# Performance work log

Measured on AMD Instinct MI355X. Metric: run time of the kernel, lower is better.

Reference implementation:

```python
import math
import jax, jax.numpy as jnp
from jax import lax

D_MODEL = 2048
BATCH = 2
SEQ = 4096
DEPTH = 2
DEC_BATCH = 8
DEC_SEQ = 4
PAST_LEN = 16384

N_EVEN = (DEPTH + 1) // 2
N_ODD = DEPTH // 2
A_DK = 128
A_DV = 128
A_HEADS = (5 * D_MODEL // 8) // A_DK
A_WIDTH = A_HEADS * A_DK
A_CONV = 4
A_CHUNK = 64
B_CONFIGS = ((128, 1), (512, 4), (2048, 16))
B_NGROUPS = len(B_CONFIGS)
B_HD = 64
B_HPG = (D_MODEL - A_WIDTH) // (B_NGROUPS * B_HD)
B_WIDTH = B_NGROUPS * B_HPG * B_HD
B_QBLOCK = 128
B_SCALE = B_HD ** -0.5
C_WIDTH = D_MODEL
C_CONV = 3
FFN_DIM = 5632
N_MOD = 9
EPS = 1e-6
IN0_DIM = 4 * A_WIDTH + 2 * A_HEADS + 3 * B_WIDTH
MIX0_DIM = A_WIDTH + B_WIDTH


def rms_norm(x, gain):
    xf = x.astype(jnp.float32)
    xf = xf * lax.rsqrt(jnp.mean(xf * xf, axis=-1, keepdims=True) + EPS)
    return xf.astype(x.dtype) * gain


def l2_normalize(x):
    xf = x.astype(jnp.float32)
    return xf * lax.rsqrt(jnp.sum(xf * xf, axis=-1, keepdims=True) + EPS)


def modulate(h, shift, scale):
    return h * (1.0 + scale[:, None, :]) + shift[:, None, :]


def swiglu(h, w_up, w_down):
    g, u = jnp.split(h @ w_up, 2, axis=-1)
    return (jax.nn.silu(g) * u) @ w_down


def causal_dwconv(x, buf, w):
    width = w.shape[0]
    L = x.shape[1]
    xp = jnp.concatenate([buf, x], axis=1)
    y = xp[:, 0:L] * w[0]
    for j in range(1, width):
        y = y + xp[:, j:j + L] * w[j]
    return y, xp[:, L:]


def gated_delta_chunked(q, k, v, g, beta, S0, chunk):
    f32 = jnp.float32
    bsz, L, H, K = q.shape
    V = v.shape[-1]
    n = L // chunk

    def blk(t):
        t = t.astype(f32).reshape((bsz, n, chunk, H) + t.shape[3:])
        return jnp.moveaxis(t, (1, 3), (0, 2))

    qc, kc, vc, gc, bc = blk(q), blk(k), blk(v), blk(g), blk(beta)
    gam = jnp.cumsum(gc, axis=-1)
    idx = jnp.arange(chunk)
    causal = idx[:, None] >= idx[None, :]
    strict = idx[:, None] > idx[None, :]
    diff = gam[..., :, None] - gam[..., None, :]
    decay = jnp.where(causal, jnp.exp(jnp.where(causal, diff, 0.0)), 0.0)
    kk = jnp.einsum('nbhik,nbhjk->nbhij', kc, kc)
    tri = jnp.where(strict, bc[..., :, None] * kk * decay, 0.0) + jnp.eye(chunk, dtype=f32)
    rhs = jnp.concatenate([vc * bc[..., None], kc * (bc * jnp.exp(gam))[..., None]], axis=-1)
    sol = lax.linalg.triangular_solve(tri, rhs, left_side=True, lower=True, unit_diagonal=True)
    u_val, w_key = sol[..., :V], sol[..., V:]
    qk = jnp.einsum('nbhik,nbhjk->nbhij', qc, kc) * decay
    q_dec = qc * jnp.exp(gam)[..., None]
    k_dec = kc * jnp.exp(gam[..., -1:] - gam)[..., None]
    g_tot = jnp.exp(gam[..., -1])

    def step(S, xs):
        u_i, w_i, qk_i, qd_i, kd_i, gt_i = xs
        u = u_i - jnp.einsum('bhck,bhkv->bhcv', w_i, S)
        o = jnp.einsum('bhck,bhkv->bhcv', qd_i, S) + jnp.einsum('bhij,bhjv->bhiv', qk_i, u)
        S = S * gt_i[..., None, None] + jnp.einsum('bhck,bhcv->bhkv', kd_i, u)
        return S, o

    S_fin, o = lax.scan(step, S0.astype(f32), (u_val, w_key, qk, q_dec, k_dec, g_tot))
    o = jnp.moveaxis(o, (0, 2), (1, 3)).reshape(bsz, L, H, V)
    return o, S_fin


def dilated_swa(q, k, v, kv_pasts, pos0):
    bsz, L = q.shape[:2]
    qb = math.gcd(L, B_QBLOCK)
    starts = jnp.arange(0, L, qb)
    outs, lses, new_kv = [], [], []
    for g, (win, dil) in enumerate(B_CONFIGS):
        qg = q[:, :, g]
        kv_new = jnp.stack([k[:, :, g], v[:, :, g]], axis=2)
        kv_past = kv_pasts[g]
        n_past = kv_past.shape[1]
        pad = jnp.zeros((bsz, win - n_past) + kv_new.shape[2:], kv_new.dtype)
        kv_full = jnp.concatenate([pad, kv_past, kv_new], axis=1)
        n_keys = win // dil + 1
        qi = jnp.arange(qb)[:, None]
        mi = jnp.arange(n_keys)[None, :]
        loc = win + qi - dil * mi

        def block(i0):
            kv_blk = lax.dynamic_slice_in_dim(kv_full, i0, win + qb, axis=1)
            kv_sel = kv_blk[:, loc]
            q_blk = lax.dynamic_slice_in_dim(qg, i0, qb, axis=1)
            s = jnp.einsum('bqhd,bqmhd->bhqm', q_blk, kv_sel[:, :, :, 0]).astype(jnp.float32) * B_SCALE
            valid = (pos0 + i0 + qi - dil * mi) >= 0
            s = jnp.where(valid, s, -jnp.inf)
            smax = jnp.max(s, axis=-1, keepdims=True)
            p = jnp.exp(s - smax)
            den = jnp.sum(p, axis=-1, keepdims=True)
            o = jnp.einsum('bhqm,bqmhd->bqhd', (p / den).astype(qg.dtype), kv_sel[:, :, :, 1])
            return o, (smax + jnp.log(den))[..., 0]

        o, lse = lax.map(block, starts)
        outs.append(jnp.moveaxis(o, 0, 1).reshape(bsz, L, B_HPG, B_HD))
        lses.append(jnp.transpose(lse, (1, 0, 3, 2)).reshape(bsz, L, B_HPG))
        keep = n_past if n_past > 0 else min(win, L)
        new_kv.append(jnp.concatenate([kv_past, kv_new], axis=1)[:, -keep:])
    alpha = jax.nn.softmax(jnp.stack(lses, axis=0), axis=0)
    y = jnp.concatenate([outs[g] * alpha[g][..., None].astype(outs[g].dtype) for g in range(B_NGROUPS)], axis=2)
    return y.reshape(bsz, L, B_WIDTH), new_kv


def even_mixer(h, pos0, S0, conv_buf, kv_pasts, w_in, conv_w, a_log, dt_bias, onorm, w_out):
    bsz, L, _ = h.shape
    proj = h @ w_in
    qkv_a, z_a, a_a, b_a, qkv_b = jnp.split(
        proj, [3 * A_WIDTH, 4 * A_WIDTH, 4 * A_WIDTH + A_HEADS, 4 * A_WIDTH + 2 * A_HEADS], axis=-1)
    qkv_a, new_conv = causal_dwconv(qkv_a, conv_buf, conv_w)
    qkv_a = jax.nn.silu(qkv_a).reshape(bsz, L, 3, A_HEADS, A_DK)
    q_a = l2_normalize(qkv_a[:, :, 0]) * (A_DK ** -0.5)
    k_a = l2_normalize(qkv_a[:, :, 1])
    v_a = qkv_a[:, :, 2]
    beta = jax.nn.sigmoid(b_a.astype(jnp.float32))
    g_log = -jnp.exp(a_log.astype(jnp.float32)) * jax.nn.softplus(a_a.astype(jnp.float32) + dt_bias.astype(jnp.float32))
    o_a, S_new = gated_delta_chunked(q_a, k_a, v_a, g_log, beta, S0, math.gcd(L, A_CHUNK))
    o_a = rms_norm(o_a.astype(h.dtype), onorm) * jax.nn.silu(z_a.reshape(bsz, L, A_HEADS, A_DV))
    qkv_b = qkv_b.reshape(bsz, L, 3, B_NGROUPS, B_HPG, B_HD)
    o_b, new_kv = dilated_swa(qkv_b[:, :, 0], qkv_b[:, :, 1], qkv_b[:, :, 2], kv_pasts, pos0)
    mix = jnp.concatenate([o_a.reshape(bsz, L, A_WIDTH), o_b], axis=-1) @ w_out
    return mix, S_new.astype(S0.dtype), new_conv, new_kv


def short_conv_mixer(h, conv_buf, w_in, conv_w, w_out):
    bg, cg, xt = jnp.split(h @ w_in, 3, axis=-1)
    y, new_buf = causal_dwconv(cg * xt, conv_buf, conv_w)
    return (bg * y) @ w_out, new_buf


def trunk(x, c, pos0, st_S, st_conv, st_kv, st_sc, p):
    new_S, new_conv, new_sc = [], [], []
    new_kv = [[] for _ in range(B_NGROUPS)]
    for l in range(DEPTH):
        mod = jax.nn.silu(c) @ p['ada_w'][l] + p['ada_b'][l]
        sh1, sc1, g1, sh2, sc2, g2, sh3, sc3, g3 = jnp.split(mod, N_MOD, axis=-1)
        h = modulate(rms_norm(x, p['ln_ffn1'][l]), sh1, sc1)
        x = x + 0.5 * g1[:, None, :] * swiglu(h, p['ffn_w_up'][l, 0], p['ffn_w_down'][l, 0])
        h = modulate(rms_norm(x, p['ln_mix'][l]), sh2, sc2)
        if l % 2 == 0:
            e = l // 2
            mix, S_e, conv_e, kv_e = even_mixer(
                h, pos0, st_S[e], st_conv[e], [kv[e] for kv in st_kv],
                p['w_in0'][e], p['gdn_conv_w'][e], p['gdn_a_log'][e], p['gdn_dt_bias'][e],
                p['gdn_onorm'][e], p['w_out0'][e])
            new_S.append(S_e)
            new_conv.append(conv_e)
            for gi in range(B_NGROUPS):
                new_kv[gi].append(kv_e[gi])
        else:
            o = l // 2
            mix, sc_o = short_conv_mixer(h, st_sc[o], p['sc_w_in'][o], p['sc_conv_w'][o], p['sc_w_out'][o])
            new_sc.append(sc_o)
        x = x + g2[:, None, :] * mix
        h = modulate(rms_norm(x, p['ln_ffn2'][l]), sh3, sc3)
        x = x + 0.5 * g3[:, None, :] * swiglu(h, p['ffn_w_up'][l, 1], p['ffn_w_down'][l, 1])
    y = rms_norm(x, p['ln_final'])
    return (y, jnp.stack(new_S), jnp.stack(new_conv), jnp.stack(new_kv[0]), jnp.stack(new_kv[1]),
            jnp.stack(new_kv[2]), jnp.stack(new_sc))


def setup_inputs(seed: int = 0) -> dict:
    key = jax.random.key(seed)
    ks = iter(jax.random.split(key, 40))
    f32 = jnp.float32

    def nrm(shape, scale):
        return jax.random.normal(next(ks), shape, f32) * scale

    D = D_MODEL
    dt = jnp.exp(jax.random.uniform(next(ks), (N_EVEN, A_HEADS), f32, math.log(1e-3), math.log(1e-1)))
    return {
        'x_prompt': nrm((BATCH, SEQ, D), 1.0),
        'x_sample': nrm((DEC_BATCH, DEC_SEQ, D), 1.0),
        'c_prompt': nrm((BATCH, D), 1.0),
        'c_sample': nrm((DEC_BATCH, D), 1.0),
        'state_gdn_S': nrm((N_EVEN, DEC_BATCH, A_HEADS, A_DK, A_DV), 0.5),
        'state_gdn_conv': nrm((N_EVEN, DEC_BATCH, A_CONV - 1, 3 * A_WIDTH), 1.0),
        'cache_swa_kv_g0': nrm((N_EVEN, DEC_BATCH, min(B_CONFIGS[0][0], PAST_LEN), 2, B_HPG, B_HD), 1.0),
        'cache_swa_kv_g1': nrm((N_EVEN, DEC_BATCH, min(B_CONFIGS[1][0], PAST_LEN), 2, B_HPG, B_HD), 1.0),
        'cache_swa_kv_g2': nrm((N_EVEN, DEC_BATCH, min(B_CONFIGS[2][0], PAST_LEN), 2, B_HPG, B_HD), 1.0),
        'state_sconv': nrm((N_ODD, DEC_BATCH, C_CONV - 1, C_WIDTH), 1.0),
        'ada_w': nrm((DEPTH, D, N_MOD * D), D ** -0.5),
        'ada_b': nrm((DEPTH, N_MOD * D), 0.02),
        'ln_ffn1': 1.0 + nrm((DEPTH, D), 0.05),
        'ln_mix': 1.0 + nrm((DEPTH, D), 0.05),
        'ln_ffn2': 1.0 + nrm((DEPTH, D), 0.05),
        'ln_final': 1.0 + nrm((D,), 0.05),
        'ffn_w_up': nrm((DEPTH, 2, D, 2 * FFN_DIM), D ** -0.5),
        'ffn_w_down': nrm((DEPTH, 2, FFN_DIM, D), FFN_DIM ** -0.5),
        'w_in0': nrm((N_EVEN, D, IN0_DIM), D ** -0.5),
        'gdn_conv_w': nrm((N_EVEN, A_CONV, 3 * A_WIDTH), A_CONV ** -0.5),
        'gdn_a_log': jnp.log(jax.random.uniform(next(ks), (N_EVEN, A_HEADS), f32, 1.0, 16.0)),
        'gdn_dt_bias': dt + jnp.log(-jnp.expm1(-dt)),
        'gdn_onorm': 1.0 + nrm((N_EVEN, A_DV), 0.05),
        'w_out0': nrm((N_EVEN, MIX0_DIM, D), MIX0_DIM ** -0.5),
        'sc_w_in': nrm((N_ODD, D, 3 * C_WIDTH), D ** -0.5),
        'sc_conv_w': nrm((N_ODD, C_CONV, C_WIDTH), C_CONV ** -0.5),
        'sc_w_out': nrm((N_ODD, C_WIDTH, D), C_WIDTH ** -0.5),
    }
# ... rest of the reference not shown
```

## Files before the change

kernel.hip:

```cpp
#include <hip/hip_runtime.h>
#include <cstdio>
#include <cstdint>

#ifndef MK_N_LAUNCHES
#define MK_N_LAUNCHES 1
#endif

namespace pg8 {
#define PG8_LAS __attribute__((address_space(3)))
typedef unsigned short bf16_t;
typedef short bf16x8 __attribute__((ext_vector_type(8)));
typedef float f32x4 __attribute__((ext_vector_type(4)));
typedef unsigned u32x4 __attribute__((ext_vector_type(4)));
constexpr int BM = 256, BK = 64, HALF = 128, HTB = HALF * BK * 2, STAGE_BYTES = 8 * HTB, NXCD = 8, WGM = 8;

__host__ __device__ __forceinline__ int lds_byte(int r, int c) { const int st = (r >> 4) * 2 + (c >> 5), rr = r & 15, cc = c & 31, ob = rr * 64 + cc * 2; return st * 1024 + (ob ^ (((ob >> 9) & 1) << 5)); }
__host__ __device__ __forceinline__ void stage_rc(int b, int& R, int& C) { const int st = b / 1024, sb = b % 1024, swz = sb ^ (((sb >> 9) & 1) << 5); R = (st >> 1) * 16 + swz / 64; C = (st & 1) * 32 + (swz % 64) / 2; }
__host__ __device__ __forceinline__ int perm32(int rho) { const int n = rho >> 4, i = rho & 15; return 8 * (i >> 2) + 4 * n + (i & 3); }

struct Unit { int pm, pn; };
struct Gemm { const bf16_t* A; const bf16_t* Bt; int M, N, K; };

struct StaticOrder {
    int nM, nN, nwg, G, c;
// ... 316 lines not shown
    if ((++_sp & 255u) == 0u) { if (xb_ld(&(bar)[XB_TMO])) break; if (_sp > XB_SPIN_CAP) { atomicAdd(&(bar)[XB_TMO], 1u); break; } } } } while (0)

struct XcdBarrier {
    unsigned* bar; unsigned x;
    volatile LAS unsigned* st;
};
__device__ __forceinline__ XcdBarrier xcd_barrier_post(unsigned* bar, volatile LAS unsigned* st) {
    XcdBarrier b; b.bar = bar; b.x = xb_xcc_id(); b.st = st;
    if (threadIdx.x == 0) (void)xb_add(&bar[XB_XCNT(b.x)], 1u);
    return b;
}
__device__ __forceinline__ void xcd_barrier_complete(unsigned* bar, unsigned x, unsigned& nloc, unsigned& nx) {
    const unsigned G = gridDim.x * gridDim.y * gridDim.z;
    unsigned sum, cnt, mine, sp = 0u;
    for (;;) {
        sum = 0u; cnt = 0u; mine = 0u;
#pragma unroll
        for (unsigned j = 0; j < 16; ++j) { const unsigned c = xb_ld(&bar[XB_XCNT(j)]); sum += c; cnt += (c > 0u) ? 1u : 0u; mine = (j == x) ? c : mine; }
        if (sum == G) break;
        __builtin_amdgcn_s_sleep(1);
        if ((++sp & 255u) == 0u) { if (xb_ld(&bar[XB_TMO])) break; if (sp > XB_SPIN_CAP) { atomicAdd(&bar[XB_TMO], 1u); break; } }
    }
    nloc = mine > 0u ? mine : 1u; nx = cnt > 0u ? cnt : 1u;
}
__device__ __forceinline__ void xcd_barrier(const XcdBarrier& b) {
    asm volatile("s_waitcnt vmcnt(0)" ::: "memory");
    __syncthreads();
    if (threadIdx.x == 0) {
        unsigned* bar = b.bar;
        __builtin_amdgcn_s_waitcnt(0);
        unsigned nloc = b.st[0], nx = b.st[1];
        if (nloc == 0u) { xcd_barrier_complete(bar, b.x, nloc, nx); b.st[0] = nloc; b.st[1] = nx; }
        const unsigned old = xb_add(&bar[XB_XSUB(b.x)], 1u);
        const unsigned gen = old / nloc;
        if (old + 1u == (gen + 1u) * nloc) {
            __builtin_amdgcn_fence(__ATOMIC_RELEASE, "agent");
            asm volatile("s_waitcnt vmcnt(0)" ::: "memory");
            const unsigned og = xb_add(&bar[XB_TOP], 1u);
            const unsigned tg = og / nx;
            if (og + 1u == (tg + 1u) * nx) xb_add(&bar[XB_TOPGEN], 1u);
            else XB_SPIN(xb_ld(&bar[XB_TOPGEN]) == tg, bar);
            __builtin_amdgcn_fence(__ATOMIC_ACQUIRE, "agent");
            xb_add(&bar[XB_XGEN(b.x)], 1u);
            asm volatile("s_waitcnt vmcnt(0)" ::: "memory");
        } else {
            XB_SPIN(xb_ld(&bar[XB_XGEN(b.x)]) == gen, bar);
            __builtin_amdgcn_fence(__ATOMIC_ACQUIRE, "agent");
            asm volatile("s_waitcnt vmcnt(0)" ::: "memory");
        }
    }
    __syncthreads();
}

struct Args { const float* in[27]; float* out; unsigned char* ws; int ph_lo, ph_hi; };
struct Frame {
    LAS unsigned char* lds;
    volatile LAS unsigned* MISC;
    gu32* ctl;
    int tid, lane, wave;
    int vcu, G;
    float* out;
    unsigned char* ws;
};

__device__ __forceinline__ float wave_sum(float v) {
#pragma unroll
    for (int o = 1; o < 64; o <<= 1) v += __shfl_xor(v, o);
    return v;
}
__device__ __forceinline__ float wave_max(float v) {
#pragma unroll
    for (int o = 1; o < 64; o <<= 1) v = fmaxf(v, __shfl_xor(v, o));
    return v;
}

__device__ __forceinline__ int src_col(int kind, int rr) {
    if (kind == 0) return rr;
    if (kind == 1) { const int t = rr >> 8, cc = rr & 255; return cc < 128 ? t * 128 + cc : FF + t * 128 + (cc - 128); }
    if (kind == 2) { if (rr < 5120) return rr; if (rr < 7424) return rr + 20; if (rr < 7444) return rr - 7424 + 5120; return -1; }
    if (rr < 2048) return rr;
    { const int q = rr - 2048, t = q >> 8, cc = q & 255; return cc < 128 ? 2048 + t * 128 + cc : 4096 + t * 128 + (cc - 128); }
}
__device__ __forceinline__ void p0_conv_task(const float* W, int K, int N, bf16* WT, int kind, int task, int nblk, int lane) {
    const int kb = task / nblk, nb = task % nblk, rr0 = 256 * nb + 4 * lane;
    const int sc = src_col(kind, rr0);
    const float* src = W + (size_t)(64 * kb) * N + (sc >= 0 ? sc : 0);
    bf16* dst = WT + (size_t)rr0 * K + 64 * kb;
#pragma unroll 2
    for (int ks = 0; ks < 8; ++ks) {
        f32x4 v[8];
#pragma unroll
        for (int j = 0; j < 8; ++j) v[j] = sc >= 0 ? *(const f32x4*)(src + (size_t)(8 * ks + j) * N) : (f32x4){0.f, 0.f, 0.f, 0.f};
#pragma unroll
        for (int e = 0; e < 4; ++e) { v4u o; o.x = pk2(v[0][e], v[1][e]); o.y = pk2(v[2][e], v[3][e]); o.z = pk2(v[4][e], v[5][e]); o.w = pk2(v[6][e], v[7][e]);
            *(GAS v4u*)(dst + (size_t)e * K + 8 * ks) = o; }
    }
}
__device__ __forceinline__ void p0_weights(Frame& F, const Args& args) {
    const int gw = F.vcu * NWAVES + F.wave, NGW = F.G * NWAVES;
    constexpr int I_UP = (D / 64) * (NUP / 256), I_DN = (FF / 64) * (D / 256), I_IN0 = (D / 64) * (IN0P / 256), I_O = (D / 64) * (D / 256), I_IN1 = (D / 64) * (IN1 / 256);
    constexpr int NITEMS = 4 * I_UP + 4 * I_DN + I_IN0 + I_O + I_IN1 + I_O;
    for (int it = gw; it < NITEMS; it += NGW) {
        int r = it;
        if (r < 4 * I_UP) { const int w = r / I_UP; r -= w * I_UP;
            p0_conv_task((args.in[16]) + (size_t)w * D * NUP, D, NUP, (bf16*)(F.ws + WS_WUP + w * WUP_STRIDE), 1, r, NUP / 256, F.lane); continue; }
        r -= 4 * I_UP;
        if (r < 4 * I_DN) { const int w = r / I_DN; r -= w * I_DN;
            p0_conv_task((args.in[17]) + (size_t)w * FF * D, FF, D, (bf16*)(F.ws + WS_WDN + w * WDN_STRIDE), 0, r, D / 256, F.lane); continue; }
        r -= 4 * I_DN;
        if (r < I_IN0) { p0_conv_task((args.in[18]), D, IN0, (bf16*)(F.ws + WS_WIN0), 2, r, IN0P / 256, F.lane); continue; }
        r -= I_IN0;
        if (r < I_O) { p0_conv_task((args.in[23]), D, D, (bf16*)(F.ws + WS_WOUT0), 0, r, D / 256, F.lane); continue; }
        r -= I_O;
        if (r < I_IN1) { p0_conv_task((args.in[24]), D, IN1, (bf16*)(F.ws + WS_WIN1), 3, r, IN1 / 256, F.lane); continue; }
        r -= I_IN1;
        p0_conv_task((args.in[26]), D, D, (bf16*)(F.ws + WS_WOUT1), 0, r, D / 256, F.lane);
    }
}
__device__ __forceinline__ void p0_mod(Frame& F, const Args& args) {
    LAS float* SC = (LAS float*)(F.lds + RING_OFF);
    LAS float* RED = (LAS float*)(F.lds + RING_OFF + 81920);
    __syncthreads();
    for (int i = F.tid; i < NSEQ * D; i += NWAVES * 64) { const int s = i / D, k = i % D; const float c = s < NBP ? (args.in[2])[s * D + k] : (args.in[3])[(s - NBP) * D + k];
        SC[k * NSEQ + s] = c / (1.0f + __expf(-c)); }
    __syncthreads();
    for (int slab = F.vcu; slab < 256; slab += F.G) {
        const int l = slab >> 7, n0 = (slab & 127) * 144;
        float acc[NSEQ][4];
#pragma unroll
        for (int s = 0; s < NSEQ; ++s) { acc[s][0] = 0.f; acc[s][1] = 0.f; acc[s][2] = 0.f; acc[s][3] = 0.f; }
        if (F.lane < 36) {
            const float* wp = (args.in[10]) + ((size_t)l * D + F.wave * 256) * NMOD + n0 + 4 * F.lane;
            const LAS float* sp = SC + (F.wave * 256) * NSEQ;
#pragma unroll 8
            for (int k = 0; k < 256; ++k) { const f32x4 w = *(const f32x4*)(wp + (size_t)k * NMOD);
#pragma unroll
                for (int s = 0; s < NSEQ; ++s) { const float c = sp[k * NSEQ + s]; acc[s][0] += c * w[0]; acc[s][1] += c * w[1]; acc[s][2] += c * w[2]; acc[s][3] += c * w[3]; } }
#pragma unroll
            for (int s = 0; s < NSEQ; ++s)
#pragma unroll
                for (int j = 0; j < 4; ++j) RED[(F.wave * NSEQ + s) * 144 + 4 * F.lane + j] = acc[s][j];
        }
        __syncthreads();
        for (int i = F.tid; i < NSEQ * 144; i += NWAVES * 64) { const int s = i / 144, j = i % 144; float v = (args.in[11])[l * NMOD + n0 + j];
#pragma unroll
            for (int w = 0; w < 8; ++w) v += RED[(w * NSEQ + s) * 144 + j];
            ((float*)(F.ws + WS_MOD))[((size_t)l * NSEQ + s) * NMOD + n0 + j] = v; }
        __syncthreads();
    }
}

__device__ __forceinline__ void norm_phase(Frame& F, const Args& args, const float* gain, const float* shift, const float* scale, bool first) {
    const int gw = F.vcu * NWAVES + F.wave, NGW = F.G * NWAVES;
    for (int m = gw; m < MP; m += NGW) {
        GAS v4u* o16 = (GAS v4u*)(((bf16*)(F.ws + WS_H)) + (size_t)m * D);
        if (m >= MV) {
#pragma unroll
            for (int j = 0; j < 4; ++j) o16[64 * j + F.lane] = (v4u){0u, 0u, 0u, 0u};
            continue; }
        const float* src = first ? (m < MPROMPT ? (args.in[0]) + (size_t)m * D : (args.in[1]) + (size_t)(m - MPROMPT) * D) : ((float*)(F.ws + WS_X)) + (size_t)m * D;
        const int seq = pg8::seq_of_row(m);
        f32x4 v[4][2]; float ss = 0.f;
#pragma unroll
        for (int j = 0; j < 4; ++j)
#pragma unroll
            for (int h = 0; h < 2; ++h) { v[j][h] = *(const f32x4*)(src + 512 * j + 8 * F.lane + 4 * h); ss += (v[j][h].x * v[j][h].x + v[j][h].y * v[j][h].y) + (v[j][h].z * v[j][h].z + v[j][h].w * v[j][h].w); }
        if (first) {
#pragma unroll
            for (int j = 0; j < 4; ++j)
#pragma unroll
                for (int h = 0; h < 2; ++h) *(f32x4*)(((float*)(F.ws + WS_X)) + (size_t)m * D + 512 * j + 8 * F.lane + 4 * h) = v[j][h]; }
        const float rstd = 1.0f / sqrtf(wave_sum(ss) * (1.0f / D) + EPS);
        const float* shp = shift + (size_t)seq * NMOD; const float* scp = scale + (size_t)seq * NMOD;
#pragma unroll
        for (int j = 0; j < 4; ++j) { float r[8];
#pragma unroll
            for (int h = 0; h < 2; ++h) { const int e = 512 * j + 8 * F.lane + 4 * h; const f32x4 g = *(const f32x4*)(gain + e), sh = *(const f32x4*)(shp + e), sc = *(const f32x4*)(scp + e);
                const f32x4 y = (v[j][h] * rstd) * g * (sc + 1.0f) + sh; r[4 * h + 0] = y.x; r[4 * h + 1] = y.y; r[4 * h + 2] = y.z; r[4 * h + 3] = y.w; }
            v4u o; o.x = pk2(r[0], r[1]); o.y = pk2(r[2], r[3]); o.z = pk2(r[4], r[5]); o.w = pk2(r[6], r[7]);
            o16[64 * j + F.lane] = o; }
    }
}
__device__ __forceinline__ void final_norm_phase(Frame& F, const Args& args) {
    const int gw = F.vcu * NWAVES + F.wave, NGW = F.G * NWAVES;
    for (int m = gw; m < MV; m += NGW) {
        const float* src = ((float*)(F.ws + WS_X)) + (size_t)m * D; float* dst = F.out + O_YP + (size_t)m * D;
        f32x4 v[8]; float ss = 0.f;
#pragma unroll
        for (int j = 0; j < 8; ++j) { v[j] = *(const f32x4*)(src + 256 * j + 4 * F.lane); ss += (v[j].x * v[j].x + v[j].y * v[j].y) + (v[j].z * v[j].z + v[j].w * v[j].w); }
        const float rstd = 1.0f / sqrtf(wave_sum(ss) * (1.0f / D) + EPS);
#pragma unroll
        for (int j = 0; j < 8; ++j) { const f32x4 g = *(const f32x4*)((args.in[15]) + 256 * j + 4 * F.lane); *(f32x4*)(dst + 256 * j + 4 * F.lane) = (v[j] * rstd) * g; }
    }
}

__device__ __forceinline__ float softplus_f(float x) { return x > 20.f ? x : log1pf(__expf(x)); }
__device__ __forceinline__ void gdn_prep(Frame& F, const Args& args) {
    const int gw = F.vcu * NWAVES + F.wave, NGW = F.G * NWAVES;
    for (int id = gw; id < MV * AH; id += NGW) {
        const int m = id / AH, h = id % AH;
// ... 517 lines not shown
        if (s < NBP) F.out[O_PSC + (size_t)(s * 2 + j) * D + c] = bf2f(P[(size_t)(s * SEQ + SEQ - 2 + j) * D + c]);
        else { const int sb = s - NBP; F.out[O_SSC + (size_t)(sb * 2 + j) * D + c] = bf2f(P[(size_t)(MPROMPT + sb * LSMP + 2 + j) * D + c]); } }
}


template <int MODE, int KSPLIT, int NSB>
__device__ __forceinline__ void skinny_phase(Frame& F, const bf16* Abase, const bf16* Bt, const int K, const int ntasks, const float* gate, const float scale) {
    static_assert(KSPLIT == 1 || MODE == 1, "only the residual epilogue accumulates");
    LAS float* T = (LAS float*)(F.lds + RING_OFF);
    const int r = F.lane & 31, h = F.lane >> 5, kw = K / (8 * KSPLIT), ns = kw >> 4;
    unsigned char* ws = F.ws;
    for (int tk_ = F.G - 1 - (int)blockIdx.x; tk_ < ntasks * KSPLIT; tk_ += F.G) {
        const int tsk = tk_ / KSPLIT, kq = tk_ % KSPLIT;
        int row0, row1;
        if (MODE == 0) { row0 = 256 * (tsk >> 2) + 32 * (tsk & 3); row1 = row0 + 128; }
        else if (MODE == 3 && tsk >= 32) { const int j = tsk - 32; row0 = 256 * (8 + (j >> 2)) + 32 * (j & 3); row1 = row0 + 128; }
        else { row0 = 64 * tsk; row1 = row0 + 32; }
        const int kbeg = (kq * 8 + F.wave) * kw + 8 * h;
        const bf16* w0 = Bt + (size_t)(row0 + r) * K + kbeg;
        const bf16* w1 = Bt + (size_t)(row1 + r) * K + kbeg;
        const bf16* tk = Abase + (size_t)(MPROMPT + r) * K + kbeg;
        f32x16 acc0, acc1;
#pragma unroll
        for (int i = 0; i < 16; ++i) { acc0[i] = 0.f; acc1[i] = 0.f; }
#pragma unroll 1
        for (int s0 = 0; s0 < ns; s0 += NSB) {
            bf16x8s a0[NSB], a1[NSB], bb[NSB];
#pragma unroll
            for (int s = 0; s < NSB; ++s) { a0[s] = *(const bf16x8s*)(w0 + 16 * (s0 + s)); a1[s] = *(const bf16x8s*)(w1 + 16 * (s0 + s)); bb[s] = *(const bf16x8s*)(tk + 16 * (s0 + s)); }
#pragma unroll
            for (int s = 0; s < NSB; ++s) { acc0 = __builtin_amdgcn_mfma_f32_32x32x16_bf16(a0[s], bb[s], acc0, 0, 0, 0); acc1 = __builtin_amdgcn_mfma_f32_32x32x16_bf16(a1[s], bb[s], acc1, 0, 0, 0); }
        }
        __syncthreads();
#pragma unroll
        for (int i = 0; i < 16; ++i) { const int n = (i & 3) + 8 * (i >> 2) + 4 * h;
            T[((F.wave * 2 + 0) * 32 + n) * 32 + r] = acc0[i]; T[((F.wave * 2 + 1) * 32 + n) * 32 + r] = acc1[i]; }
        __syncthreads();
        const int tok = F.tid & 31, n0 = 2 * (F.tid >> 5), row = MPROMPT + tok;
        float v[2][2];
#pragma unroll
        for (int t = 0; t < 2; ++t)
#pragma unroll
            for (int e = 0; e < 2; ++e) { float a = 0.f;
#pragma unroll
                for (int w = 0; w < 8; ++w) a += T[((w * 2 + t) * 32 + n0 + e) * 32 + tok];
                v[t][e] = a; }
        if (MODE == 0) { const int ocol = (row0 >> 8) * 128 + (row0 & 127) + n0;
            *(unsigned*)((bf16*)(ws + WS_ACT) + (size_t)row * FF + ocol) = pk2(pg8::silu_f(v[0][0]) * v[1][0], pg8::silu_f(v[0][1]) * v[1][1]); }
        else if (MODE == 1) { const int seq = pg8::seq_of_row(row);
#pragma unroll
            for (int t = 0; t < 2; ++t) { const int col = (t ? row1 : row0) + n0; float* xp = (float*)(ws + WS_X) + (size_t)row * D + col; const float* gp = gate + (size_t)seq * NMOD + col;
                const f32x2 gv = *(const f32x2*)gp;
                if (KSPLIT == 1) { f32x2 xv = *(f32x2*)xp; xv.x += scale * gv.x * v[t][0]; xv.y += scale * gv.y * v[t][1]; *(f32x2*)xp = xv; }
                else { __hip_atomic_fetch_add(xp, scale * gv.x * v[t][0], __ATOMIC_RELAXED, __HIP_MEMORY_SCOPE_AGENT); __hip_atomic_fetch_add(xp + 1, scale * gv.y * v[t][1], __ATOMIC_RELAXED, __HIP_MEMORY_SCOPE_AGENT); } } }
        else if (MODE == 2) {
            if (row0 < PLD) {
#pragma unroll
                for (int t = 0; t < 2; ++t) *(unsigned*)((bf16*)(ws + WS_PROJ) + (size_t)row * PLD + (t ? row1 : row0) + n0) = pk2(v[t][0], v[t][1]); }
            else { *(f32x2*)((float*)(ws + WS_AB) + (size_t)row * 32 + n0) = (f32x2){v[0][0], v[0][1]}; } }
        else {
            if (row0 < D) {
#pragma unroll
                for (int t = 0; t < 2; ++t) *(unsigned*)((bf16*)(ws + WS_PROJ) + (size_t)row * D + (t ? row1 : row0) + n0) = pk2(v[t][0], v[t][1]); }
            else { const int pcol = ((row0 >> 8) - 8) * 128 + (row0 & 127) + n0;
                *(unsigned*)((bf16*)(ws + WS_PROJ) + (size_t)MP * D + (size_t)row * D + pcol) = pk2(v[0][0] * v[1][0], v[0][1] * v[1][1]); } }
    }
    __syncthreads();
}

#define IN_PH() (lo <= pid && pid < hi)
#define SEAM() do { if (MK_N_LAUNCHES == 1 && lo <= pid && pid + 1 < hi) xcd_barrier(bar); ++pid; } while (0)
template <int L, int SUB>
__device__ __forceinline__ void sublayer(Frame& F, const Args& args, const XcdBarrier& bar, int& pid, const int lo, const int hi) {
    unsigned char* ws = F.ws;
    const float* modl = (const float*)(ws + WS_MOD) + (size_t)L * NSEQ * NMOD;
    if (IN_PH()) { const float* gain = args.in[SUB == 0 ? 12 : (SUB == 1 ? 13 : 14)] + (size_t)L * D;
        norm_phase(F, args, gain, modl + (size_t)(3 * SUB) * D, modl + (size_t)(3 * SUB + 1) * D, L == 0 && SUB == 0); }
    SEAM();
    if constexpr (SUB != 1) {
        constexpr int f = SUB >> 1;
        if (IN_PH()) { pg8::Gemm g{(const pg8::bf16_t*)(ws + WS_H), (const pg8::bf16_t*)(ws + WS_WUP + (size_t)(L * 2 + f) * WUP_STRIDE), MPROMPT, NUP, D}; pg8::StaticOrder S; S.init(MPROMPT, NUP, F.G, (int)blockIdx.x);
            pg8::EpiSwiglu E{(pg8::bf16_t*)(ws + WS_ACT), FF};
            pg8::gemm_phase<pg8::EpiSwiglu, pg8::StaticOrder, true, true>(F.lds + RING_OFF, g, S, E);
            skinny_phase<0, 1, 8>(F, (const bf16*)(ws + WS_H), (const bf16*)(ws + WS_WUP + (size_t)(L * 2 + f) * WUP_STRIDE), D, 176, nullptr, 0.f); }
        SEAM();
        if (IN_PH()) { pg8::Gemm g{(const pg8::bf16_t*)(ws + WS_ACT), (const pg8::bf16_t*)(ws + WS_WDN + (size_t)(L * 2 + f) * WDN_STRIDE), MPROMPT, D, FF}; pg8::StaticOrder S; S.init(MPROMPT, D, F.G, (int)blockIdx.x);
            pg8::EpiResid E{(float*)(ws + WS_X), modl + (size_t)(3 * SUB + 2) * D, 0.5f};
            pg8::gemm_phase<pg8::EpiResid, pg8::StaticOrder, true, true>(F.lds + RING_OFF, g, S, E);
            skinny_phase<1, 1, 11>(F, (const bf16*)(ws + WS_ACT), (const bf16*)(ws + WS_WDN + (size_t)(L * 2 + f) * WDN_STRIDE), FF, 32, modl + (size_t)(3 * SUB + 2) * D, 0.5f); }
        SEAM();
    } else {
        if constexpr (L == 0) {
            if (IN_PH()) { pg8::Gemm g{(const pg8::bf16_t*)(ws + WS_H), (const pg8::bf16_t*)(ws + WS_WIN0), MPROMPT, IN0P, D}; pg8::StaticOrder S; S.init(MPROMPT, IN0P, F.G, (int)blockIdx.x);
                pg8::EpiIn0 E{(pg8::bf16_t*)(ws + WS_PROJ), PLD, (float*)(ws + WS_AB)};
                pg8::gemm_phase<pg8::EpiIn0, pg8::StaticOrder, true, true>(F.lds + RING_OFF, g, S, E);
                skinny_phase<2, 1, 8>(F, (const bf16*)(ws + WS_H), (const bf16*)(ws + WS_WIN0), D, 117, nullptr, 0.f); }
            SEAM();
            if (IN_PH()) { gdn_prep(F, args); swa_prompt(F, args); swa_sample(F, args); mixer0_copies(F, args); }
            SEAM();
            if (IN_PH()) { gdn_chunk_prep(F, args); }
            SEAM();
            if (IN_PH()) { gdn_chunk_scan(F, args); __syncthreads(); gdn_scan_naive(F, args); }
            SEAM();
            if (IN_PH()) { mixer0_gate(F, args); }
            SEAM();
        } else {
            if (IN_PH()) { pg8::Gemm g{(const pg8::bf16_t*)(ws + WS_H), (const pg8::bf16_t*)(ws + WS_WIN1), MPROMPT, IN1, D}; pg8::StaticOrder S; S.init(MPROMPT, IN1, F.G, (int)blockIdx.x);
                pg8::EpiIn1 E{(pg8::bf16_t*)(ws + WS_PROJ), (pg8::bf16_t*)(ws + WS_PROJ) + (size_t)MP * D};
                pg8::gemm_phase<pg8::EpiIn1, pg8::StaticOrder, true, true>(F.lds + RING_OFF, g, S, E);
                skinny_phase<3, 1, 8>(F, (const bf16*)(ws + WS_H), (const bf16*)(ws + WS_WIN1), D, 96, nullptr, 0.f); }
            SEAM();
            if (IN_PH()) { mixer1_conv(F, args); }
            SEAM();
        }
        if (IN_PH()) { pg8::Gemm g{(const pg8::bf16_t*)(ws + WS_MIX), (const pg8::bf16_t*)(ws + (L == 0 ? WS_WOUT0 : WS_WOUT1)), MPROMPT, D, D}; pg8::StaticOrder S; S.init(MPROMPT, D, F.G, (int)blockIdx.x);
            pg8::EpiResid E{(float*)(ws + WS_X), modl + (size_t)(3 * SUB + 2) * D, 1.0f};
            pg8::gemm_phase<pg8::EpiResid, pg8::StaticOrder, true, true>(F.lds + RING_OFF, g, S, E);
            skinny_phase<1, 1, 8>(F, (const bf16*)(ws + WS_MIX), (const bf16*)(ws + (L == 0 ? WS_WOUT0 : WS_WOUT1)), D, 32, modl + (size_t)(3 * SUB + 2) * D, 1.0f); }
        SEAM();
    }
}

__global__ void __launch_bounds__(NWAVES * 64, 2) fwd(Args args) {
    extern __shared__ __attribute__((aligned(16))) unsigned char lds[];
    Frame F;
    F.lds = (LAS unsigned char*)lds;
    F.MISC = (volatile LAS unsigned*)(F.lds + MISC_OFF);
    F.tid = threadIdx.x; F.lane = F.tid & 63; F.wave = __builtin_amdgcn_readfirstlane(F.tid >> 6);
    F.G = gridDim.x; { const int bx = blockIdx.x; F.vcu = (F.G % 8 == 0) ? (bx % 8) * (F.G / 8) + bx / 8 : bx; }
    F.ws = args.ws; F.out = args.out;
    F.ctl = (gu32*)(args.ws + WS_CTL);
    for (int u = F.tid; u < (LDS_BYTES - LDSCTL_OFF) / 4; u += NWAVES * 64) ((LAS unsigned*)(F.lds + LDSCTL_OFF))[u] = 0u;
    __syncthreads();
    XcdBarrier bar; bar.bar = (unsigned*)(F.ctl + CW_BAR); bar.x = 0; bar.st = nullptr;
    if (MK_N_LAUNCHES == 1) bar = xcd_barrier_post((unsigned*)(F.ctl + CW_BAR), F.MISC + 8);

    const int lo = args.ph_lo, hi = args.ph_hi;
    int pid = 0;
    if (IN_PH()) { p0_weights(F, args); p0_mod(F, args); }
    SEAM();
    sublayer<0, 0>(F, args, bar, pid, lo, hi);
    sublayer<0, 1>(F, args, bar, pid, lo, hi);
    sublayer<0, 2>(F, args, bar, pid, lo, hi);
    sublayer<1, 0>(F, args, bar, pid, lo, hi);
    sublayer<1, 1>(F, args, bar, pid, lo, hi);
    sublayer<1, 2>(F, args, bar, pid, lo, hi);
    if (IN_PH()) { final_norm_phase(F, args); }
}
#undef IN_PH
#undef SEAM
constexpr int N_PHASES = 1 + (3 + 3 + 4 + 3) + (3 + 3 + 3 + 1) + 1;

extern "C" void kernel_launch(void* const* d_in, const int* in_sizes, int n_in, void* d_out, int out_size, void* d_ws, size_t ws_size, hipStream_t stream) {
    static int grid = 0;
    if (grid == 0) {
        if (n_in != 27 || out_size != (int)O_END || ws_size < WS_END) { fprintf(stderr, "kernel_launch: expected 27 inputs, %zu outputs, >= %zu B workspace; got %d, %d, %zu\n", (size_t)O_END, (size_t)WS_END, n_in, out_size, ws_size); grid = -1; return; }
        int dev = 0, cus = 0, per_cu = 0;
        if (hipGetDevice(&dev) != hipSuccess || hipDeviceGetAttribute(&cus, hipDeviceAttributeMultiprocessorCount, dev) != hipSuccess) { fprintf(stderr, "kernel_launch: device query failed\n"); grid = -1; return; }
        if (hipFuncSetAttribute((const void*)fwd, hipFuncAttributeMaxDynamicSharedMemorySize, LDS_BYTES) != hipSuccess) { fprintf(stderr, "kernel_launch: hipFuncSetAttribute failed\n"); grid = -1; return; }
        if (hipOccupancyMaxActiveBlocksPerMultiprocessor(&per_cu, (const void*)fwd, NWAVES * 64, LDS_BYTES) != hipSuccess || per_cu < 1)
            fprintf(stderr, "kernel_launch: note: occupancy query reports %d workgroups per CU\n", per_cu);
        (void)hipGetLastError();
        grid = cus;
    }
    if (grid < 0) return;
    if (hipMemsetAsync((char*)d_ws + WS_CTL, 0, CTL_ZERO_BYTES, stream) != hipSuccess) { fprintf(stderr, "kernel_launch: memset failed\n"); return; }
    Args a{};
    for (int i = 0; i < 27; ++i) a.in[i] = (const float*)d_in[i];
    a.out = (float*)d_out; a.ws = (unsigned char*)d_ws;
    if (MK_N_LAUNCHES == 1) {
        a.ph_lo = 0; a.ph_hi = N_PHASES;
        hipLaunchKernelGGL(fwd, dim3(grid), dim3(NWAVES * 64), LDS_BYTES, stream, a);
    } else {
        for (int p = 0; p < N_PHASES; ++p) { a.ph_lo = p; a.ph_hi = p + 1; hipLaunchKernelGGL(fwd, dim3(grid), dim3(NWAVES * 64), LDS_BYTES, stream, a); }
    }
    const hipError_t le = hipPeekAtLastError();
    if (le != hipSuccess) fprintf(stderr, "kernel_launch: launch failed: %s\n", hipGetErrorName(le));
}
```

Before: 3.905 ms.

## Defer weight fp32-to-bf16 conversion into idle slack of later phases

Weight conversion is split into finer 128-column tasks, and only the weights needed by the first layer's early GEMMs are converted upfront in phase 0. The rest is deferred: most of it is converted by blocks left idle during the GDN scan phase, and the final FFN weights are converted during the layer-1 up-projection phases. The aim is to shorten the serial startup phase by hiding conversion work in phases that leave compute units underused. Risks include load imbalance or contention with the phases that host the work, and each deferred weight must be ready before the phase that uses it, which depends on the phase barriers.

```diff
diff --git a/kernel.hip b/kernel.hip
--- a/kernel.hip
+++ b/kernel.hip
@@ -422,40 +422,47 @@
     { const int q = rr - 2048, t = q >> 8, cc = q & 255; return cc < 128 ? 2048 + t * 128 + cc : 4096 + t * 128 + (cc - 128); }
 }
 __device__ __forceinline__ void p0_conv_task(const float* W, int K, int N, bf16* WT, int kind, int task, int nblk, int lane) {
-    const int kb = task / nblk, nb = task % nblk, rr0 = 256 * nb + 4 * lane;
+    const int kb = task / nblk, nb = task % nblk, rr0 = 128 * nb + 2 * lane;
     const int sc = src_col(kind, rr0);
     const float* src = W + (size_t)(64 * kb) * N + (sc >= 0 ? sc : 0);
     bf16* dst = WT + (size_t)rr0 * K + 64 * kb;
-#pragma unroll 2
-    for (int ks = 0; ks < 8; ++ks) {
-        f32x4 v[8];
-#pragma unroll
-        for (int j = 0; j < 8; ++j) v[j] = sc >= 0 ? *(const f32x4*)(src + (size_t)(8 * ks + j) * N) : (f32x4){0.f, 0.f, 0.f, 0.f};
-#pragma unroll
-        for (int e = 0; e < 4; ++e) { v4u o; o.x = pk2(v[0][e], v[1][e]); o.y = pk2(v[2][e], v[3][e]); o.z = pk2(v[4][e], v[5][e]); o.w = pk2(v[6][e], v[7][e]);
+    f32x2 v[64];
+#pragma unroll
+    for (int j = 0; j < 64; ++j) v[j] = sc >= 0 ? *(const f32x2*)(src + (size_t)j * N) : (f32x2){0.f, 0.f};
+#pragma unroll
+    for (int e = 0; e < 2; ++e)
+#pragma unroll
+        for (int ks = 0; ks < 8; ++ks) { v4u o; o.x = pk2(v[8 * ks][e], v[8 * ks + 1][e]); o.y = pk2(v[8 * ks + 2][e], v[8 * ks + 3][e]); o.z = pk2(v[8 * ks + 4][e], v[8 * ks + 5][e]); o.w = pk2(v[8 * ks + 6][e], v[8 * ks + 7][e]);
             *(GAS v4u*)(dst + (size_t)e * K + 8 * ks) = o; }
-    }
-}
-__device__ __forceinline__ void p0_weights(Frame& F, const Args& args) {
-    const int gw = F.vcu * NWAVES + F.wave, NGW = F.G * NWAVES;
-    constexpr int I_UP = (D / 64) * (NUP / 256), I_DN = (FF / 64) * (D / 256), I_IN0 = (D / 64) * (IN0P / 256), I_O = (D / 64) * (D / 256), I_IN1 = (D / 64) * (IN1 / 256);
-    constexpr int NITEMS = 4 * I_UP + 4 * I_DN + I_IN0 + I_O + I_IN1 + I_O;
-    for (int it = gw; it < NITEMS; it += NGW) {
+}
+constexpr int CVI_UP = (D / 64) * (NUP / 128), CVI_DN = (FF / 64) * (D / 128), CVI_IN0 = (D / 64) * (IN0P / 128), CVI_O = (D / 64) * (D / 128), CVI_IN1 = (D / 64) * (IN1 / 128);
+constexpr int CV_P0 = CVI_UP + CVI_DN + CVI_IN0;
+constexpr int CV_SCAN = CV_P0 + CVI_O + CVI_UP + CVI_DN + CVI_IN1 + CVI_O + CVI_UP + CVI_DN;
+constexpr int CV_T1 = CV_SCAN + CVI_UP;
+constexpr int CV_END = CV_T1 + CVI_DN;
+__device__ __forceinline__ void convert_items(Frame& F, const Args& args, const int lo, const int hi, const int widx, const int nw) {
+#pragma unroll 1
+    for (int it = lo + widx; it < hi; it += nw) {
         int r = it;
-        if (r < 4 * I_UP) { const int w = r / I_UP; r -= w * I_UP;
-            p0_conv_task((args.in[16]) + (size_t)w * D * NUP, D, NUP, (bf16*)(F.ws + WS_WUP + w * WUP_STRIDE), 1, r, NUP / 256, F.lane); continue; }
-        r -= 4 * I_UP;
-        if (r < 4 * I_DN) { const int w = r / I_DN; r -= w * I_DN;
-            p0_conv_task((args.in[17]) + (size_t)w * FF * D, FF, D, (bf16*)(F.ws + WS_WDN + w * WDN_STRIDE), 0, r, D / 256, F.lane); continue; }
-        r -= 4 * I_DN;
-        if (r < I_IN0) { p0_conv_task((args.in[18]), D, IN0, (bf16*)(F.ws + WS_WIN0), 2, r, IN0P / 256, F.lane); continue; }
-        r -= I_IN0;
-        if (r < I_O) { p0_conv_task((args.in[23]), D, D, (bf16*)(F.ws + WS_WOUT0), 0, r, D / 256, F.lane); continue; }
-        r -= I_O;
-        if (r < I_IN1) { p0_conv_task((args.in[24]), D, IN1, (bf16*)(F.ws + WS_WIN1), 3, r, IN1 / 256, F.lane); continue; }
-        r -= I_IN1;
-        p0_conv_task((args.in[26]), D, D, (bf16*)(F.ws + WS_WOUT1), 0, r, D / 256, F.lane);
-    }
+        if (r < CVI_UP) { p0_conv_task((args.in[16]), D, NUP, (bf16*)(F.ws + WS_WUP), 1, r, NUP / 128, F.lane); continue; } r -= CVI_UP;
+        if (r < CVI_DN) { p0_conv_task((args.in[17]), FF, D, (bf16*)(F.ws + WS_WDN), 0, r, D / 128, F.lane); continue; } r -= CVI_DN;
+        if (r < CVI_IN0) { p0_conv_task((args.in[18]), D, IN0, (bf16*)(F.ws + WS_WIN0), 2, r, IN0P / 128, F.lane); continue; } r -= CVI_IN0;
+        if (r < CVI_O) { p0_conv_task((args.in[23]), D, D, (bf16*)(F.ws + WS_WOUT0), 0, r, D / 128, F.lane); continue; } r -= CVI_O;
+        if (r < CVI_UP) { p0_conv_task((args.in[16]) + (size_t)1 * D * NUP, D, NUP, (bf16*)(F.ws + WS_WUP + 1 * WUP_STRIDE), 1, r, NUP / 128, F.lane); continue; } r -= CVI_UP;
+        if (r < CVI_DN) { p0_conv_task((args.in[17]) + (size_t)1 * FF * D, FF, D, (bf16*)(F.ws + WS_WDN + 1 * WDN_STRIDE), 0, r, D / 128, F.lane); continue; } r -= CVI_DN;
+        if (r < CVI_IN1) { p0_conv_task((args.in[24]), D, IN1, (bf16*)(F.ws + WS_WIN1), 3, r, IN1 / 128, F.lane); continue; } r -= CVI_IN1;
+        if (r < CVI_O) { p0_conv_task((args.in[26]), D, D, (bf16*)(F.ws + WS_WOUT1), 0, r, D / 128, F.lane); continue; } r -= CVI_O;
+        if (r < CVI_UP) { p0_conv_task((args.in[16]) + (size_t)2 * D * NUP, D, NUP, (bf16*)(F.ws + WS_WUP + 2 * WUP_STRIDE), 1, r, NUP / 128, F.lane); continue; } r -= CVI_UP;
+        if (r < CVI_DN) { p0_conv_task((args.in[17]) + (size_t)2 * FF * D, FF, D, (bf16*)(F.ws + WS_WDN + 2 * WDN_STRIDE), 0, r, D / 128, F.lane); continue; } r -= CVI_DN;
+        if (r < CVI_UP) { p0_conv_task((args.in[16]) + (size_t)3 * D * NUP, D, NUP, (bf16*)(F.ws + WS_WUP + 3 * WUP_STRIDE), 1, r, NUP / 128, F.lane); continue; } r -= CVI_UP;
+        p0_conv_task((args.in[17]) + (size_t)3 * FF * D, FF, D, (bf16*)(F.ws + WS_WDN + 3 * WDN_STRIDE), 0, r, D / 128, F.lane);
+    }
+}
+__device__ __forceinline__ void p0_weights(Frame& F, const Args& args) { convert_items(F, args, 0, CV_P0, F.vcu * NWAVES + F.wave, F.G * NWAVES); }
+__device__ __forceinline__ void convert_slack(Frame& F, const Args& args, const int lo, const int hi, const int idx, const int first, const int nwv) {
+    if (F.wave >= nwv) return;
+    if (F.G > first) { if (idx >= first) convert_items(F, args, lo, hi, (idx - first) * nwv + F.wave, (F.G - first) * nwv); }
+    else convert_items(F, args, lo, hi, idx * nwv + F.wave, F.G * nwv);
 }
 __device__ __forceinline__ void p0_mod(Frame& F, const Args& args) {
     LAS float* SC = (LAS float*)(F.lds + RING_OFF);
@@ -1139,7 +1146,8 @@
         if (IN_PH()) { pg8::Gemm g{(const pg8::bf16_t*)(ws + WS_H), (const pg8::bf16_t*)(ws + WS_WUP + (size_t)(L * 2 + f) * WUP_STRIDE), MPROMPT, NUP, D}; pg8::StaticOrder S; S.init(MPROMPT, NUP, F.G, (int)blockIdx.x);
             pg8::EpiSwiglu E{(pg8::bf16_t*)(ws + WS_ACT), FF};
             pg8::gemm_phase<pg8::EpiSwiglu, pg8::StaticOrder, true, true>(F.lds + RING_OFF, g, S, E);
-            skinny_phase<0, 1, 8>(F, (const bf16*)(ws + WS_H), (const bf16*)(ws + WS_WUP + (size_t)(L * 2 + f) * WUP_STRIDE), D, 176, nullptr, 0.f); }
+            skinny_phase<0, 1, 8>(F, (const bf16*)(ws + WS_H), (const bf16*)(ws + WS_WUP + (size_t)(L * 2 + f) * WUP_STRIDE), D, 176, nullptr, 0.f);
+            if constexpr (L == 1) { if (f == 0) convert_slack(F, args, CV_SCAN, CV_T1, (int)blockIdx.x, 128, 4); else convert_slack(F, args, CV_T1, CV_END, (int)blockIdx.x, 128, 4); } }
         SEAM();
         if (IN_PH()) { pg8::Gemm g{(const pg8::bf16_t*)(ws + WS_ACT), (const pg8::bf16_t*)(ws + WS_WDN + (size_t)(L * 2 + f) * WDN_STRIDE), MPROMPT, D, FF}; pg8::StaticOrder S; S.init(MPROMPT, D, F.G, (int)blockIdx.x);
             pg8::EpiResid E{(float*)(ws + WS_X), modl + (size_t)(3 * SUB + 2) * D, 0.5f};
@@ -1157,7 +1165,7 @@
             SEAM();
             if (IN_PH()) { gdn_chunk_prep(F, args); }
             SEAM();
-            if (IN_PH()) { gdn_chunk_scan(F, args); __syncthreads(); gdn_scan_naive(F, args); }
+            if (IN_PH()) { gdn_chunk_scan(F, args); __syncthreads(); gdn_scan_naive(F, args); convert_slack(F, args, CV_P0, CV_SCAN, F.vcu, NBP * AH * 4, 2); }
             SEAM();
             if (IN_PH()) { mixer0_gate(F, args); }
             SEAM();
```

After: 3.653 ms. -6.5%, faster.
